# Performance work log

Hardware: AMD Instinct MI355X
Metric: run time of the kernel (lower is better)

Reference implementation:

```python
"""Two-layer hybrid residual trunk for a chunk-causal streaming encoder.

Each layer (Hymba-style parallel head groups, Gemma-2 sandwich norms):
  u      = RMSNorm_pre(x)
  proj   = u @ W_in   (one combined projection; columns partitioned into
           [MLA c_q | MLA c_kv | MLA shared rotary key | SSD z | SSD xBC | SSD dt])
  y_att  = multi-head latent attention (low-rank q and kv, decoupled rotary key),
           block-causal over chunks of CHUNK frames
  y_ssd  = Mamba-2 SSD mixer (grouped B/C, causal depthwise conv, chunked scan,
           SiLU gate + grouped RMSNorm)
  x      = x + RMSNorm_post( concat(y_att, y_ssd) @ W_out )
  x      = x + RMSNorm_post2( relu(RMSNorm_pre2(x) @ W_up)^2 @ W_down )

Inputs : x (BATCH, SEQ, D_MODEL) float32, positions (BATCH, SEQ) int32 absolute
         frame indices (stream offset + arange), per-layer parameters stacked on a
         leading DEPTH axis.
Output : (BATCH, SEQ, D_MODEL).
"""
import math
import jax, jax.numpy as jnp
from jax import lax

D_MODEL = 1024
BATCH = 8
SEQ = 8192
DEPTH = 2

CHUNK = 64
Q_BLOCK = 128
EPS = 1e-6

MLA_HEADS = 8
QK_NOPE_DIM = 64
QK_ROPE_DIM = 32
V_HEAD_DIM = 64
Q_LORA_RANK = 768
KV_LORA_RANK = 256
ROPE_THETA = 10000.0
MLA_WIDTH = MLA_HEADS * V_HEAD_DIM

SSD_HEADS = 8
SSD_HEAD_DIM = 64
SSD_INNER = SSD_HEADS * SSD_HEAD_DIM
SSD_GROUPS = 2
SSD_STATE = 128
CONV_WIDTH = 4
CONV_DIM = SSD_INNER + 2 * SSD_GROUPS * SSD_STATE

MIX_WIDTH = MLA_WIDTH + SSD_INNER
D_FF = 4 * D_MODEL
IN_PROJ_DIM = Q_LORA_RANK + KV_LORA_RANK + QK_ROPE_DIM + SSD_INNER + CONV_DIM + SSD_HEADS


def rms_norm(x, w):
    xf = x.astype(jnp.float32)
    xf = xf * lax.rsqrt(jnp.mean(xf * xf, axis=-1, keepdims=True) + EPS)
    return xf.astype(x.dtype) * w


def rope_tables(positions):
    inv_freq = ROPE_THETA ** (-jnp.arange(0, QK_ROPE_DIM, 2, dtype=jnp.float32) / QK_ROPE_DIM)
    ang = positions[..., None].astype(jnp.float32) * inv_freq
    return jnp.cos(ang), jnp.sin(ang)


def apply_rope(t, cos, sin):
    half = t.shape[-1] // 2
    t1 = t[..., :half].astype(jnp.float32)
    t2 = t[..., half:].astype(jnp.float32)
    return jnp.concatenate([t1 * cos - t2 * sin, t2 * cos + t1 * sin], axis=-1).astype(t.dtype)


def mla_mixer(c_q, c_kv, k_rope, cos, sin, q_norm_w, w_uq, kv_norm_w, w_ukv):
    """Multi-head latent attention with block-causal chunk mask. Returns (B, S, MLA_WIDTH)."""
    B, S, _ = c_q.shape
    q = (rms_norm(c_q, q_norm_w) @ w_uq).reshape(B, S, MLA_HEADS, QK_NOPE_DIM + QK_ROPE_DIM)
    q_nope = q[..., :QK_NOPE_DIM]
    q_rope = apply_rope(q[..., QK_NOPE_DIM:], cos[:, :, None], sin[:, :, None])
    k_rope = apply_rope(k_rope, cos, sin)
    kv = (rms_norm(c_kv, kv_norm_w) @ w_ukv).reshape(B, S, MLA_HEADS, QK_NOPE_DIM + V_HEAD_DIM)
    k_nope = kv[..., :QK_NOPE_DIM]
    v = kv[..., QK_NOPE_DIM:]
    scale = (QK_NOPE_DIM + QK_ROPE_DIM) ** -0.5
    nb = S // Q_BLOCK
    key_chunk = jnp.arange(S) // CHUNK

    def to_blocks(t):
        return jnp.moveaxis(t.reshape(B, nb, Q_BLOCK, *t.shape[2:]), 1, 0)

    def attend(args):
        blk, qn, qr = args
        s = (jnp.einsum("bqhd,bkhd->bhqk", qn, k_nope, preferred_element_type=jnp.float32)
             + jnp.einsum("bqhr,bkr->bhqk", qr, k_rope, preferred_element_type=jnp.float32)) * scale
        q_chunk = (blk * Q_BLOCK + jnp.arange(Q_BLOCK)) // CHUNK
        allowed = key_chunk[None, :] <= q_chunk[:, None]
        s = jnp.where(allowed[None, None], s, -jnp.inf)
        p = jax.nn.softmax(s, axis=-1).astype(v.dtype)
        return jnp.einsum("bhqk,bkhd->bqhd", p, v)

    o = lax.map(attend, (jnp.arange(nb), to_blocks(q_nope), to_blocks(q_rope)))
    return jnp.moveaxis(o, 0, 1).reshape(B, S, MLA_WIDTH)


def causal_depthwise_conv(x, w, b):
    """x (B, S, C), w (CONV_WIDTH, C), b (C,); left-padded causal depthwise conv."""
    S = x.shape[1]
    xp = jnp.pad(x, ((0, 0), (CONV_WIDTH - 1, 0), (0, 0)))
    y = xp[:, 0:S] * w[0]
    for k in range(1, CONV_WIDTH):
        y = y + xp[:, k:k + S] * w[k]
    return y + b


def segsum(a):
    """a (..., L) -> (..., L, L) with out[i, j] = sum_{j<t<=i} a[t] for i>=j else -inf."""
    L = a.shape[-1]
    cs = jnp.cumsum(a, axis=-1)
    diff = cs[..., :, None] - cs[..., None, :]
    tril = jnp.tril(jnp.ones((L, L), dtype=bool))
    return jnp.where(tril, diff, -jnp.inf)


def ssd_chunked(x, dt, A, Bm, Cm):
    """Mamba-2 SSD. x (B,S,H,P), dt (B,S,H), A (H,), Bm/Cm (B,S,G,N); all float32."""
    Bsz, S, H, P = x.shape
    nc = S // CHUNK
    rep = H // SSD_GROUPS
    xdt = (x * dt[..., None]).reshape(Bsz, nc, CHUNK, H, P)
    a = jnp.transpose((dt * A).reshape(Bsz, nc, CHUNK, H), (0, 3, 1, 2))
    Bh = jnp.repeat(Bm, rep, axis=2).reshape(Bsz, nc, CHUNK, H, SSD_STATE)
    Ch = jnp.repeat(Cm, rep, axis=2).reshape(Bsz, nc, CHUNK, H, SSD_STATE)
    a_cs = jnp.cumsum(a, axis=-1)
    decay_in = jnp.exp(segsum(a))
    scores = jnp.einsum("bclhn,bcshn->bhcls", Ch, Bh) * decay_in
    y_diag = jnp.einsum("bhcls,bcshp->bclhp", scores, xdt)
    decay_states = jnp.exp(a_cs[..., -1:] - a_cs)
    states = jnp.einsum("bcshn,bhcs,bcshp->bchpn", Bh, decay_states, xdt)
    chunk_decay = jnp.exp(a_cs[..., -1])

    def step(h, inp):
        st, dec = inp
        return h * dec[..., None, None] + st, h

    init = jnp.zeros((Bsz, H, P, SSD_STATE), dtype=x.dtype)
    _, prev = lax.scan(step, init, (jnp.moveaxis(states, 1, 0), jnp.moveaxis(chunk_decay, 2, 0)))
    prev = jnp.moveaxis(prev, 0, 1)
    y_off = jnp.einsum("bclhn,bchpn,bhcl->bclhp", Ch, prev, jnp.exp(a_cs))
    return (y_diag + y_off).reshape(Bsz, S, H, P)


def ssd_mixer(z, xbc, dt_raw, conv_w, conv_b, dt_bias, a_log, d_skip, ssd_norm_w):
    """Mamba-2 SSD head group. Returns (B, S, SSD_INNER)."""
    B, S, _ = z.shape
    out_dtype = z.dtype
    xbc = jax.nn.silu(causal_depthwise_conv(xbc, conv_w, conv_b)).astype(jnp.float32)
    xs = xbc[..., :SSD_INNER].reshape(B, S, SSD_HEADS, SSD_HEAD_DIM)
    Bm = xbc[..., SSD_INNER:SSD_INNER + SSD_GROUPS * SSD_STATE].reshape(B, S, SSD_GROUPS, SSD_STATE)
    Cm = xbc[..., SSD_INNER + SSD_GROUPS * SSD_STATE:].reshape(B, S, SSD_GROUPS, SSD_STATE)
    dt = jax.nn.softplus(dt_raw.astype(jnp.float32) + dt_bias.astype(jnp.float32))
    A = -jnp.exp(a_log.astype(jnp.float32))
    y = ssd_chunked(xs, dt, A, Bm, Cm) + d_skip.astype(jnp.float32)[:, None] * xs
    y = y.reshape(B, S, SSD_INNER) * jax.nn.silu(z.astype(jnp.float32))
    yg = y.reshape(B, S, SSD_GROUPS, SSD_INNER // SSD_GROUPS)
    yg = yg * lax.rsqrt(jnp.mean(yg * yg, axis=-1, keepdims=True) + EPS)
    return (yg.reshape(B, S, SSD_INNER) * ssd_norm_w.astype(jnp.float32)).astype(out_dtype)


def setup_inputs(seed: int = 0) -> dict:
    key = jax.random.key(seed)
    ks = jax.random.split(key, 24)
    f32 = jnp.float32

    def normal(k, shape, scale):
        return jax.random.normal(k, shape, f32) * scale

    def gain(k, shape):
        return 1.0 + 0.02 * jax.random.normal(k, shape, f32)

    x = jax.random.normal(ks[0], (BATCH, SEQ, D_MODEL), f32)
    offset = jax.random.randint(ks[1], (BATCH, 1), 0, 4096, dtype=jnp.int32)
    positions = (offset + jnp.arange(SEQ, dtype=jnp.int32)[None, :]).astype(jnp.int32)
    dt0 = jnp.exp(jax.random.uniform(ks[2], (DEPTH, SSD_HEADS), f32)
                  * (math.log(0.1) - math.log(0.001)) + math.log(0.001))
    dt_bias = dt0 + jnp.log(-jnp.expm1(-dt0))
    a_log = jnp.log(jax.random.uniform(ks[3], (DEPTH, SSD_HEADS), f32, minval=1.0, maxval=16.0))
    return {
        "x": x,
        "positions": positions,
        "pre_mix_norm": gain(ks[4], (DEPTH, D_MODEL)),
        "w_in": normal(ks[5], (DEPTH, D_MODEL, IN_PROJ_DIM), D_MODEL ** -0.5),
        "q_norm": gain(ks[6], (DEPTH, Q_LORA_RANK)),
        "w_uq": normal(ks[7], (DEPTH, Q_LORA_RANK, MLA_HEADS * (QK_NOPE_DIM + QK_ROPE_DIM)), Q_LORA_RANK ** -0.5),
        "kv_norm": gain(ks[8], (DEPTH, KV_LORA_RANK)),
        "w_ukv": normal(ks[9], (DEPTH, KV_LORA_RANK, MLA_HEADS * (QK_NOPE_DIM + V_HEAD_DIM)), KV_LORA_RANK ** -0.5),
        "conv_w": normal(ks[10], (DEPTH, CONV_WIDTH, CONV_DIM), CONV_WIDTH ** -0.5),
        "conv_b": normal(ks[11], (DEPTH, CONV_DIM), 0.01),
        "dt_bias": dt_bias,
        "a_log": a_log,
        "d_skip": gain(ks[12], (DEPTH, SSD_HEADS)),
        "ssd_norm": gain(ks[13], (DEPTH, SSD_INNER)),
        "w_out": normal(ks[14], (DEPTH, MIX_WIDTH, D_MODEL), MIX_WIDTH ** -0.5),
        "post_mix_norm": gain(ks[15], (DEPTH, D_MODEL)),
        "pre_mlp_norm": gain(ks[16], (DEPTH, D_MODEL)),
        "w_up": normal(ks[17], (DEPTH, D_MODEL, D_FF), D_MODEL ** -0.5),
        "w_down": normal(ks[18], (DEPTH, D_FF, D_MODEL), D_FF ** -0.5),
        "post_mlp_norm": gain(ks[19], (DEPTH, D_MODEL)),
    }


def reference(x, positions, pre_mix_norm, w_in, q_norm, w_uq, kv_norm, w_ukv, conv_w, conv_b,
              dt_bias, a_log, d_skip, ssd_norm, w_out, post_mix_norm, pre_mlp_norm, w_up,
              w_down, post_mlp_norm):
    cos, sin = rope_tables(positions)
    s1 = Q_LORA_RANK
    s2 = s1 + KV_LORA_RANK
    s3 = s2 + QK_ROPE_DIM
    s4 = s3 + SSD_INNER
    s5 = s4 + CONV_DIM
    h = x
    for l in range(DEPTH):
        u = rms_norm(h, pre_mix_norm[l])
        proj = u @ w_in[l]
        c_q, c_kv, k_rope = proj[..., :s1], proj[..., s1:s2], proj[..., s2:s3]
        z, xbc, dt_raw = proj[..., s3:s4], proj[..., s4:s5], proj[..., s5:]
        y_att = mla_mixer(c_q, c_kv, k_rope, cos, sin, q_norm[l], w_uq[l], kv_norm[l], w_ukv[l])
        y_ssd = ssd_mixer(z, xbc, dt_raw, conv_w[l], conv_b[l], dt_bias[l], a_log[l], d_skip[l], ssd_norm[l])
        mixed = jnp.concatenate([y_att, y_ssd], axis=-1) @ w_out[l]
        h = h + rms_norm(mixed, post_mix_norm[l])
        m = rms_norm(h, pre_mlp_norm[l])
        m = jnp.square(jax.nn.relu(m @ w_up[l])) @ w_down[l]
        h = h + rms_norm(m, post_mlp_norm[l])
    return h
```

## Files before the change

### kernel.hip

```cpp
#include <hip/hip_runtime.h>
#include <hip/hip_cooperative_groups.h>
#include <cstdio>
#include <cstdint>
namespace cg = cooperative_groups;

#ifndef MK_COOP
#define MK_COOP 1
#endif

#ifndef PH_MASK
#define PH_MASK 0x1fff
#endif
#define LAS __attribute__((address_space(3)))
typedef unsigned short bf16_t;
typedef short bf16x8 __attribute__((ext_vector_type(8)));
typedef short s16x4 __attribute__((ext_vector_type(4)));
typedef float f32x4 __attribute__((ext_vector_type(4)));
typedef float f32x16 __attribute__((ext_vector_type(16)));
typedef unsigned u32x4 __attribute__((ext_vector_type(4)));
typedef unsigned u32x2 __attribute__((ext_vector_type(2)));
typedef float f32x2_t __attribute__((ext_vector_type(2)));
typedef __bf16 bf16x2_t __attribute__((ext_vector_type(2)));

constexpr int BATCH = 8, SEQ = 8192, DM = 1024, T = BATCH * SEQ;
// ... 133 lines not shown
            PG8_WAIT_L(8); PG8_BAR; PG8_WAIT_L(0); PG8_MMA(0, 0, At, B0); PG8_BAR; PG8_SCHED;
            PG8_LDB(B1, 0, 1); PG8_STAGE(PG8_SB(0, 0), b2, voffB);
            PG8_BAR; PG8_WAIT_L(0); PG8_MMA(0, 1, At, B1); PG8_BAR;
            PG8_LDA(At, 0, 1); PG8_STAGE(PG8_SA(0, 0), a2, voffA);
            PG8_BAR; PG8_WAIT_L(0); PG8_MMA(1, 0, At, B0); PG8_BAR; PG8_SCHED;
            PG8_STAGE(PG8_SB(0, 1), b2 + hstep, voffB);
            PG8_WAIT_V(6); PG8_BAR; PG8_MMA(1, 1, At, B1); PG8_BAR;
            PG8_LDB(B0, 1, 0); PG8_SCHED; PG8_LDA(At, 1, 0); PG8_STAGE(PG8_SA(0, 1), a2 + hstep, voffA);
            PG8_WAIT_L(8); PG8_BAR; PG8_WAIT_L(0); PG8_MMA(0, 0, At, B0); PG8_BAR; PG8_SCHED;
            PG8_LDB(B1, 1, 1); PG8_STAGE(PG8_SB(1, 0), b3, voffB);
            PG8_BAR; PG8_WAIT_L(0); PG8_MMA(0, 1, At, B1); PG8_BAR;
            PG8_LDA(At, 1, 1); PG8_STAGE(PG8_SA(1, 0), a3, voffA);
            PG8_BAR; PG8_WAIT_L(0); PG8_MMA(1, 0, At, B0); PG8_BAR; PG8_SCHED;
            PG8_STAGE(PG8_SB(1, 1), b3 + hstep, voffB);
            PG8_WAIT_V(6); PG8_BAR; PG8_MMA(1, 1, At, B1); PG8_BAR;
            }
        }
        if constexpr (ALIGN_EPI) { if (wr == 0) PG8_BAR; }
        E(acc, cur, wr, wc, fr, fq); S.done(cur);
        if (!has_next) break;
#pragma unroll
        for (int a = 0; a < 2; ++a)
#pragma unroll
            for (int b = 0; b < 2; ++b)
#pragma unroll
                for (int m = 0; m < 4; ++m)
#pragma unroll
                    for (int n = 0; n < 2; ++n) acc[a][b][m][n] = (f32x4){0.f, 0.f, 0.f, 0.f};
        cur = nxt; cA = nA; cB = nB; ++ui;
        if constexpr (ALIGN_EPI) { if (wr == 1) PG8_BAR; }
    }
    PG8_WAIT_V(0);
    if constexpr (!ALIGN_EPI) { if (wr == 0) PG8_BAR; }
    PG8_BAR;
#undef PG8_SA
#undef PG8_SB
#undef PG8_STAGE
#undef PG8_LDA
#undef PG8_LDB
#undef PG8_MMA
#undef PG8_WAIT_V
#undef PG8_WAIT_L
#undef PG8_BAR
#undef PG8_SCHED
}
}

enum { M_INPROJ = 0, M_Q = 1, M_KV = 2, M_OUT = 3, M_UP = 4 };
__device__ __forceinline__ void st_bf4(bf16_t* p, f32x4 v) { u32x2 w; w.x = pk2(v[0], v[1]); w.y = pk2(v[2], v[3]); *(u32x2*)p = w; }
__device__ __forceinline__ float dot4(f32x4 v) { return (v[0] * v[0] + v[1] * v[1]) + (v[2] * v[2] + v[3] * v[3]); }
__device__ __forceinline__ float softplusf(float x) { return x > 20.f ? x : log1pf(__expf(x)); }

__device__ __forceinline__ void st_bf8(bf16_t* p, f32x4 a, f32x4 b) { u32x4 w; w.x = pk2(a[0], a[1]); w.y = pk2(a[2], a[3]); w.z = pk2(b[0], b[1]); w.w = pk2(b[2], b[3]); *(u32x4*)p = w; }
__device__ __forceinline__ f32x4 shfl32_4(f32x4 v) { f32x4 r; r[0] = __shfl_xor(v[0], 32); r[1] = __shfl_xor(v[1], 32); r[2] = __shfl_xor(v[2], 32); r[3] = __shfl_xor(v[3], 32); return r; }
__device__ __forceinline__ void rope_perm(f32x4& v0, f32x4& v1, const float* COS, const float* SIN, int row, int fq) {
    const f32x4 p0 = shfl32_4(v0), p1 = shfl32_4(v1);
    const int i0 = 8 * (fq & 1);
    const f32x4 c0 = *(const f32x4*)(COS + (size_t)row * 16 + i0), c1 = *(const f32x4*)(COS + (size_t)row * 16 + i0 + 4);
    const f32x4 s0 = *(const f32x4*)(SIN + (size_t)row * 16 + i0), s1 = *(const f32x4*)(SIN + (size_t)row * 16 + i0 + 4);
    if (fq < 2) { v0 = v0 * c0 - p0 * s0; v1 = v1 * c1 - p1 * s1; }
    else        { v0 = v0 * c0 + p0 * s0; v1 = v1 * c1 + p1 * s1; }
}

template <int MODE> struct Epi {
    static constexpr bool PERM = true, AFTER_DRAIN = false;
    WsPtrs P; const float* dtb; bf16_t* dst;
    __device__ __forceinline__ void operator()(const f32x4 (&acc)[2][2][4][2], const pg8::Unit& u, int wr, int wc, int fr, int fq) const {
        const int pn = u.pn;
        const int rowb = u.pm * 256 + wr * 64 + fr;
#pragma unroll
        for (int ai = 0; ai < 2; ++ai)
#pragma unroll
            for (int m = 0; m < 4; ++m) {
                const int row = rowb + ai * 128 + m * 16;
                if constexpr (MODE == M_INPROJ) {
                    const float rstd = rsqrtf(P.SSQH()[row] * (1.f / 1024.f) + EPS);
                    if (pn < 10) {
                        bf16_t* d; int ld, colt;
                        if (pn < 3) { d = P.CQ(); ld = 768; colt = pn * 256; } else if (pn == 3) { d = P.CKV(); ld = 256; colt = 0; }
                        else if (pn < 6) { d = P.Z(); ld = 512; colt = (pn - 4) * 256; } else { d = P.XBC(); ld = 1024; colt = (pn - 6) * 256; }
                        bf16_t* rp = d + (size_t)row * ld + colt + wc * 32 + 8 * fq;
                        float ss = 0.f;
#pragma unroll
                        for (int bj = 0; bj < 2; ++bj) { const f32x4 v0 = acc[ai][bj][m][0] * rstd, v1 = acc[ai][bj][m][1] * rstd; if (pn < 4) ss += dot4(v0) + dot4(v1); st_bf8(rp + bj * 128, v0, v1); }
                        if (pn < 4) { ss += __shfl_xor(ss, 16); ss += __shfl_xor(ss, 32);
                            if (fq == 0) { if (pn < 3) P.SSQQ()[(size_t)row * 12 + pn * 4 + wc] = ss; else P.SSQKV()[(size_t)row * 4 + wc] = ss; } }
                    } else {
                        if (wc == 0) {
                            f32x4 v0 = acc[ai][0][m][0] * rstd, v1 = acc[ai][0][m][1] * rstd;
                            rope_perm(v0, v1, P.COS(), P.SIN(), row, fq);
                            st_bf8(P.KR() + (size_t)row * 32 + 8 * fq, v0, v1);
                        } else if (wc == 1) {
                            if (fq == 0) { const f32x4 v0 = acc[ai][0][m][0] * rstd, v1 = acc[ai][0][m][1] * rstd; f32x4 o0, o1;
#pragma unroll
                                for (int j = 0; j < 4; ++j) { o0[j] = softplusf(v0[j] + dtb[j]); o1[j] = softplusf(v1[j] + dtb[4 + j]); }
                                *(f32x4*)(P.DT() + (size_t)row * 8) = o0; *(f32x4*)(P.DT() + (size_t)row * 8 + 4) = o1; }
                        }
                    }
                    asm volatile("" ::: "memory");
                } else if constexpr (MODE == M_Q) {
                    const f32x4 s0 = *(const f32x4*)(P.SSQQ() + (size_t)row * 12), s1 = *(const f32x4*)(P.SSQQ() + (size_t)row * 12 + 4), s2 = *(const f32x4*)(P.SSQQ() + (size_t)row * 12 + 8);
                    const float ssq = ((s0[0] + s0[1]) + (s0[2] + s0[3])) + ((s1[0] + s1[1]) + (s1[2] + s1[3])) + ((s2[0] + s2[1]) + (s2[2] + s2[3]));
                    const float rstd = rsqrtf(ssq * (1.f / 768.f) + EPS) * QSCALE;
#pragma unroll
                    for (int bj = 0; bj < 2; ++bj) {
                        const int gcol = pn * 256 + bj * 128 + wc * 32;
                        f32x4 v0 = acc[ai][bj][m][0] * rstd, v1 = acc[ai][bj][m][1] * rstd;
                        if ((gcol % 96) == 64) rope_perm(v0, v1, P.COS(), P.SIN(), row, fq);
                        st_bf8(P.Q() + (size_t)row * 768 + gcol + 8 * fq, v0, v1);
                    }
                } else if constexpr (MODE == M_KV) {
                    const f32x4 s0 = *(const f32x4*)(P.SSQKV() + (size_t)row * 4);
                    const float rstd = rsqrtf(((s0[0] + s0[1]) + (s0[2] + s0[3])) * (1.f / 256.f) + EPS);
                    if (wc < 2) {
                        char* kb_ = (char*)P.KN() + (size_t)(pn * 128) * 2;
                        const unsigned off = ((unsigned)row * 512u + (unsigned)(wc * 32 + 8 * fq)) * 2u;
#pragma unroll
                        for (int bj = 0; bj < 2; ++bj) st_bf8((bf16_t*)(kb_ + (off + (unsigned)(bj * 64) * 2u)), acc[ai][bj][m][0] * rstd, acc[ai][bj][m][1] * rstd);
                    } else {
                        const int b = (u.pm * 256) >> 13;
                        char* vb_ = (char*)P.VT() + ((size_t)((b * 8 + pn * 2) * 64 + (wc - 2) * 32)) * SEQ * 2;
                        const unsigned off = ((unsigned)(8 * fq) * (unsigned)SEQ + (unsigned)(row & (SEQ - 1))) * 2u;
#pragma unroll
                        for (int bj = 0; bj < 2; ++bj)
#pragma unroll
                            for (int n = 0; n < 2; ++n) { const f32x4 v = acc[ai][bj][m][n] * rstd;
#pragma unroll
                                for (int j = 0; j < 4; ++j)
                                    *(bf16_t*)(vb_ + (off + (unsigned)((bj * 64 + n * 4 + j) * SEQ) * 2u)) = (bf16_t)(pk2(v[j], 0.f) & 0xffffu); }
                    }
                    asm volatile("" ::: "memory");
                } else if constexpr (MODE == M_OUT) {
                    bf16_t* rp = dst + (size_t)row * 1024 + pn * 256 + wc * 32 + 8 * fq;
                    float ss = 0.f;
#pragma unroll
                    for (int bj = 0; bj < 2; ++bj) { const f32x4 v0 = acc[ai][bj][m][0], v1 = acc[ai][bj][m][1]; ss += dot4(v0) + dot4(v1); st_bf8(rp + bj * 128, v0, v1); }
                    ss += __shfl_xor(ss, 16); ss += __shfl_xor(ss, 32);
                    if (fq == 0) P.SSQO()[(size_t)row * 16 + pn * 4 + wc] = ss;
                } else {
                    const float rstd = rsqrtf(P.SSQH()[row] * (1.f / 1024.f) + EPS);
                    bf16_t* rp = P.HID() + (size_t)row * DFF + pn * 256 + wc * 32 + 8 * fq;
#pragma unroll
                    for (int bj = 0; bj < 2; ++bj) {
                        f32x4 v0 = acc[ai][bj][m][0] * rstd, v1 = acc[ai][bj][m][1] * rstd;
#pragma unroll
                        for (int j = 0; j < 4; ++j) { float r0, r1; asm("v_max_f32_e32 %0, 0, %1" : "=v"(r0) : "v"(v0[j])); asm("v_max_f32_e32 %0, 0, %1" : "=v"(r1) : "v"(v1[j])); v0[j] = r0; v1[j] = r1; }
                        v0 = v0 * v0; v1 = v1 * v1;
                        u32x4 w_; w_.x = pk2(v0[0], v0[1]); w_.y = pk2(v0[2], v0[3]); w_.z = pk2(v1[0], v1[1]); w_.w = pk2(v1[2], v1[3]);
                        __builtin_nontemporal_store(w_, (u32x4*)(rp + bj * 128));
                    }
                }
            }
    }
};

__device__ __forceinline__ float wave_sum(float v) {
#pragma unroll
    for (int o = 1; o < 64; o <<= 1) v += __shfl_xor(v, o);
    return v;
}
__device__ __forceinline__ void transpose_item(const float* W, int K, int N, bf16_t* WT, const float* nw, int mapmode, LAS float* scr, int item, int lane) {
    const int nblk = (N + 31) / 32, kb = item / nblk, nb = item % nblk, k0 = 64 * kb, n0 = 32 * nb;
#pragma unroll
    for (int i = 0; i < 8; ++i) { const int kk = 8 * i + (lane >> 3); const int n = n0 + 4 * (lane & 7);
        f32x4 v = (n < N) ? *(const f32x4*)(W + (size_t)(k0 + kk) * N + n) : (f32x4){0.f, 0.f, 0.f, 0.f}; if (nw) v = v * nw[k0 + kk];
        LAS float* d = scr + kk * 33 + 4 * (lane & 7); d[0] = v[0]; d[1] = v[1]; d[2] = v[2]; d[3] = v[3]; }
    asm volatile("s_waitcnt lgkmcnt(0)" ::: "memory");
    const int c = lane & 7;
#pragma unroll
    for (int j = 0; j < 4; ++j) { const int nl = (lane >> 3) + 8 * j; const int n = n0 + nl; const LAS float* s = scr + (8 * c) * 33 + nl;
        if (n < N) {
            int row = n;
            if (mapmode) { if (n >= 1024 && n < 1056) row = 2560 + (n - 1024); else if (n >= 1056 && n < 2592) row = n - 32; }
            u32x4 o; o.x = pk2(s[0 * 33], s[1 * 33]); o.y = pk2(s[2 * 33], s[3 * 33]); o.z = pk2(s[4 * 33], s[5 * 33]); o.w = pk2(s[6 * 33], s[7 * 33]);
            *(u32x4*)(WT + (size_t)row * K + k0 + 8 * c) = o; } }
    asm volatile("s_waitcnt lgkmcnt(0)" ::: "memory");
}

__constant__ float c_invf[16] = {1.0f, 0.5623413324356079f, 0.3162277638912201f, 0.17782793939113617f, 0.10000000149011612f, 0.05623413249850273f, 0.03162277489900589f, 0.017782794311642647f,
    0.009999999776482582f, 0.005623413249850273f, 0.003162277629598975f, 0.0017782794311642647f, 0.0010000000474974513f, 0.000562341301701963f, 0.0003162277571391314f, 0.00017782794020604342f};

struct Params { const float* in[20]; float* out; unsigned char* ws; int ph_lo, ph_hi; };
typedef const __attribute__((address_space(4))) Params* KP;
__device__ __forceinline__ KP kargs() { KP q = (KP)__builtin_amdgcn_kernarg_segment_ptr(); asm volatile("" : "+s"(q)); return q; }

__device__ __forceinline__ void phase_prep(KP pk, const WsPtrs& P, LAS unsigned char* lds, int vcu, int G) {
    const int tid = tid_opaque(), lane = tid & 63, wave = __builtin_amdgcn_readfirstlane(tid >> 6);
    LAS float* scr = (LAS float*)(lds + wave * 8448);
    const int gw = vcu * 8 + wave, NGW = G * 8;
    constexpr int I_IN = 16 * 82, I_UQ = 12 * 24, I_UKV = 4 * 32, I_OUT = 16 * 32, I_UP = 16 * 128, I_DN = 64 * 32, I_L = I_IN + I_UQ + I_UKV + I_OUT + I_UP + I_DN;
    for (int it = gw; it < NLAYER * I_L; it += NGW) {
        const int l = it / I_L; int r = it % I_L;
        unsigned char* wb = pk->ws + (size_t)l * W_LSTRIDE;
        if (r < I_IN) { transpose_item(pk->in[3] + (size_t)l * 1024 * NPROJ_SRC, 1024, NPROJ_SRC, (bf16_t*)(wb + W_IN), pk->in[2] + l * 1024, 1, scr, r, lane); continue; } r -= I_IN;
        if (r < I_UQ) { transpose_item(pk->in[5] + (size_t)l * 768 * 768, 768, 768, (bf16_t*)(wb + W_UQ), pk->in[4] + l * 768, 0, scr, r, lane); continue; } r -= I_UQ;
        if (r < I_UKV) { transpose_item(pk->in[7] + (size_t)l * 256 * 1024, 256, 1024, (bf16_t*)(wb + W_UKV), pk->in[6] + l * 256, 0, scr, r, lane); continue; } r -= I_UKV;
        if (r < I_OUT) { transpose_item(pk->in[14] + (size_t)l * 1024 * 1024, 1024, 1024, (bf16_t*)(wb + W_OUT), nullptr, 0, scr, r, lane); continue; } r -= I_OUT;
        if (r < I_UP) { transpose_item(pk->in[17] + (size_t)l * 1024 * 4096, 1024, 4096, (bf16_t*)(wb + W_UP), pk->in[16] + l * 1024, 0, scr, r, lane); continue; } r -= I_UP;
        transpose_item(pk->in[18] + (size_t)l * 4096 * 1024, 4096, 1024, (bf16_t*)(wb + W_DN), nullptr, 0, scr, r, lane);
    }
    { const int gt = vcu * 512 + tid, NT_ = G * 512; constexpr int NZ16 = 216 * 1024 * 2 / 16;
      for (int i = gt; i < NLAYER * NZ16; i += NT_) { const int l = i / NZ16, r = i % NZ16;
          *(u32x4*)(pk->ws + (size_t)l * W_LSTRIDE + W_IN + (size_t)2600 * 1024 * 2 + (size_t)r * 16) = (u32x4){0u, 0u, 0u, 0u}; } }
    { const int gt = vcu * 512 + tid, NT_ = G * 512; const int* pos = (const int*)pk->in[1];
      for (int i = gt; i < T * 16; i += NT_) { const int t = i >> 4, k = i & 15;
          const float ang = (float)pos[t] * c_invf[k];
          double rev = (double)ang * 0.15915494309189535; rev -= __builtin_rint(rev); const float fr = (float)rev;
          P.COS()[i] = __builtin_amdgcn_cosf(fr); P.SIN()[i] = __builtin_amdgcn_sinf(fr); } }
    for (int row = gw; row < T; row += NGW) {
        const f32x4* xr = (const f32x4*)(pk->in[0] + (size_t)row * DM) + lane; float ss = 0.f;
        u32x2* ob = (u32x2*)(P.HB() + (size_t)row * DM) + lane;
#pragma unroll
        for (int j = 0; j < 4; ++j) { const f32x4 v = __builtin_nontemporal_load(xr + 64 * j); ss += dot4(v); u32x2 w; w.x = pk2(v[0], v[1]); w.y = pk2(v[2], v[3]); ob[64 * j] = w; }
        ss = wave_sum(ss); if (lane == 0) P.SSQH()[row] = ss;
    }
}

template <bool IN_F32, bool OUT_F32>
__device__ __forceinline__ void phase_residual(const float* hin32, float* hout32, const bf16_t* mix, const float* nw, const WsPtrs& P, int vcu, int G) {
    const int tid = tid_opaque(), lane = tid & 63, wave = __builtin_amdgcn_readfirstlane(tid >> 6);
    const int gw = vcu * 8 + wave, NGW = G * 8;
    if constexpr (!IN_F32 && !OUT_F32) {
        f32x4 wa[2], wb[2];
#pragma unroll
        for (int j = 0; j < 2; ++j) { wa[j] = *(const f32x4*)(nw + 8 * lane + 512 * j); wb[j] = *(const f32x4*)(nw + 8 * lane + 512 * j + 4); }
        for (int row0 = gw; row0 < T; row0 += 2 * NGW) {
            float sq[2]; u32x4 hw[2][2], mw[2][2];
#pragma unroll
            for (int k = 0; k < 2; ++k) { const int row = row0 + k * NGW;
                sq[k] = P.SSQO()[(size_t)row * 16 + (lane & 15)];
// ... 173 lines not shown
#pragma unroll
        for (int off = 1; off < 64; off <<= 1) { const float t = __shfl_up(a, off); if (lane >= off) a += t; }
        ((LAS float*)(lds + SL_ACS))[w * 64 + lane] = a; ((LAS float*)(lds + SL_DTL))[w * 64 + lane] = dtv;
        if (write_cdec && lane == 63) P.CDEC()[(size_t)bc * 8 + head] = __expf(a);
    }
}

#define SSD_BAR() do { asm volatile("s_waitcnt lgkmcnt(0)" ::: "memory"); __builtin_amdgcn_s_barrier(); asm volatile("" ::: "memory"); } while (0)
struct ConvIn { float wk[4][8]; float bs[8]; u32x4 raw[11]; };
__device__ __forceinline__ void ssd_conv_load(ConvIn& ci, const WsPtrs& P, const float* cw, const float* cb, size_t t0, int c, int g, int tid) {
    const int cg_ = tid & 63, rb = tid >> 6;
    const int col = cg_ < 32 ? g * 256 + cg_ * 8 : (cg_ < 48 ? 512 + g * 128 + (cg_ - 32) * 8 : 768 + g * 128 + (cg_ - 48) * 8);
    const bf16_t* src = P.XBC() + t0 * 1024 + col;
#pragma unroll
    for (int i = 0; i < 11; ++i) { const int lr = 8 * rb - 3 + i;
        if (lr < 0 && c == 0) ci.raw[i] = (u32x4){0u, 0u, 0u, 0u}; else ci.raw[i] = *(const u32x4*)(src + (ptrdiff_t)lr * 1024); }
#pragma unroll
    for (int k = 0; k < 4; ++k) { const f32x4 a = *(const f32x4*)(cw + k * 1024 + col), b2 = *(const f32x4*)(cw + k * 1024 + col + 4);
#pragma unroll
        for (int e = 0; e < 4; ++e) { ci.wk[k][e] = a[e]; ci.wk[k][4 + e] = b2[e]; } }
    { const f32x4 a = *(const f32x4*)(cb + col), b2 = *(const f32x4*)(cb + col + 4);
#pragma unroll
      for (int e = 0; e < 4; ++e) { ci.bs[e] = a[e]; ci.bs[4 + e] = b2[e]; } }
}
template <int MODE>
__device__ __forceinline__ void ssd_conv_compute(const ConvIn& ci, LAS unsigned char* lds, int tid) {
    const int cg_ = tid & 63, rb = tid >> 6;
    if (MODE == 1 && cg_ >= 48) return;
    const LAS float* ACS = (const LAS float*)(lds + SL_ACS); const LAS float* DTL = (const LAS float*)(lds + SL_DTL);
    const int hh = cg_ >> 3;
    LAS unsigned char* base; int pitch;
    if (cg_ < 32) { base = lds + SL_XT + cg_ * 16; pitch = XR_PITCH; }
    else if (cg_ < 48) { base = lds + SL_B + (cg_ - 32) * 16; pitch = (MODE == 1) ? B1_PITCH : BC_PITCH; }
    else { base = lds + SL_C + (cg_ - 48) * 16; pitch = BC_PITCH; }
#pragma unroll
    for (int r = 0; r < 8; ++r) {
        const int s0 = 8 * rb + r;
        float o[8];
#pragma unroll
        for (int e2 = 0; e2 < 4; ++e2) {
            f32x2_t a2 = {ci.bs[2 * e2], ci.bs[2 * e2 + 1]};
#pragma unroll
            for (int k = 0; k < 4; ++k) { const unsigned wd = ci.raw[r + k][e2]; const f32x2_t x2 = {bflo(wd), bfhi(wd)}; const f32x2_t w2 = {ci.wk[k][2 * e2], ci.wk[k][2 * e2 + 1]}; a2 = x2 * w2 + a2; }
            const f32x2_t n2 = a2 * (-1.4426950408889634f);
            f32x2_t d2; d2.x = __builtin_amdgcn_exp2f(n2.x); d2.y = __builtin_amdgcn_exp2f(n2.y); d2 = d2 + 1.0f;
            f32x2_t r2; r2.x = __builtin_amdgcn_rcpf(d2.x); r2.y = __builtin_amdgcn_rcpf(d2.y);
            const f32x2_t o2 = a2 * r2; o[2 * e2] = o2.x; o[2 * e2 + 1] = o2.y;
        }
        float wgt = 1.f;
        if (MODE == 1 && cg_ < 32) wgt = DTL[hh * 64 + s0] * __expf(ACS[hh * 64 + 63] - ACS[hh * 64 + s0]);
        *(LAS u32x4*)(base + s0 * pitch) = (u32x4){pk2(o[0] * wgt, o[1] * wgt), pk2(o[2] * wgt, o[3] * wgt), pk2(o[4] * wgt, o[5] * wgt), pk2(o[6] * wgt, o[7] * wgt)};
    }
}

__device__ __forceinline__ void ssd_s1_unit(LAS unsigned char* lds, const WsPtrs& P, const float* cw, const float* cb, const float* a_log, int u) {
    const int g = u & 1, c = (u >> 1) & 127, b = u >> 8;
    const int tid = tid_opaque(), lane = tid & 63, w = __builtin_amdgcn_readfirstlane(tid >> 6), r = lane & 15, q4 = lane >> 4;
    const size_t t0 = (size_t)b * SEQ + c * 64;
    ConvIn ci; ssd_conv_load(ci, P, cw, cb, t0, c, g, tid);
    ssd_scan_dt(lds, P, a_log, t0, g, b * NCHUNK + c, true);
    __syncthreads();
    ssd_conv_compute<1>(ci, lds, tid);
    __syncthreads();
    const int hh = w >> 1;
    bf16_t* sb = P.STATES() + ((size_t)((b * NCHUNK + c) * 8 + 4 * g + hh)) * 64 * 128;
#pragma unroll
    for (int pt2 = 0; pt2 < 2; ++pt2) {
        const int pt = 2 * (w & 1) + pt2;
        bf16x8 xb[2];
#pragma unroll
        for (int ks = 0; ks < 2; ++ks) xb[ks] = tr_frag(lds + SL_XT, XR_PITCH, 32 * ks, (hh * 64 + 16 * pt) * 2, lane);
#pragma unroll
        for (int nt = 0; nt < 8; ++nt) {
            f32x4 acc = {0.f, 0.f, 0.f, 0.f};
#pragma unroll
            for (int ks = 0; ks < 2; ++ks) { const bf16x8 bt = tr_frag(lds + SL_B, B1_PITCH, 32 * ks, (16 * nt) * 2, lane); acc = MFMA16(bt, xb[ks], acc); }
            st_bf4(sb + (size_t)(16 * pt + r) * 128 + 16 * nt + 4 * q4, acc);
        }
    }
    SSD_BAR();
}

__device__ __forceinline__ void ssd_s2(const WsPtrs& P, int vcu, int G) {
    for (int e = vcu * 512 + tid_opaque(); e < BATCH * 8 * 64 * 32; e += G * 512) {
        const int n4 = e & 31, pp = (e >> 5) & 63, h = (e >> 11) & 7, b = e >> 14;
        bf16_t* base = P.STATES() + ((size_t)(b * NCHUNK) * 8 + h) * 8192 + pp * 128 + n4 * 4;
        const float* dec = P.CDEC() + (size_t)(b * NCHUNK) * 8 + h;
        float h0 = 0.f, h1 = 0.f, h2 = 0.f, h3 = 0.f;
        for (int c0 = 0; c0 < NCHUNK; c0 += 16) {
            u32x2 st[16]; float d[16];
#pragma unroll
            for (int i = 0; i < 16; ++i) { st[i] = *(const u32x2*)(base + (size_t)(c0 + i) * 65536); d[i] = dec[(c0 + i) * 8]; }
            asm volatile("" ::: "memory");
#pragma unroll
            for (int i = 0; i < 16; ++i) {
                u32x2 o; o.x = pk2(h0, h1); o.y = pk2(h2, h3); *(u32x2*)(base + (size_t)(c0 + i) * 65536) = o;
                h0 = h0 * d[i] + bflo(st[i].x); h1 = h1 * d[i] + bfhi(st[i].x); h2 = h2 * d[i] + bflo(st[i].y); h3 = h3 * d[i] + bfhi(st[i].y);
            }
            asm volatile("" ::: "memory");
        }
    }
}

__device__ __forceinline__ void ssd_s3_unit(LAS unsigned char* lds, const WsPtrs& P, const float* cw, const float* cb, const float* a_log, const float* dskip, const float* nrm, int u) {
    const int g = u & 1, c = (u >> 1) & 127, b = u >> 8;
    const int tid = tid_opaque(), lane = tid & 63, w = __builtin_amdgcn_readfirstlane(tid >> 6), r = lane & 15, q4 = lane >> 4;
    const size_t t0 = (size_t)b * SEQ + c * 64;
    ConvIn ci; ssd_conv_load(ci, P, cw, cb, t0, c, g, tid);
    u32x2 zw[2][4];
    { const int hh_ = w >> 1;
#pragma unroll
      for (int a = 0; a < 2; ++a)
#pragma unroll
          for (int pt = 0; pt < 4; ++pt) zw[a][pt] = *(const u32x2*)(P.Z() + (t0 + 16 * (2 * (w & 1) + a) + r) * 512 + (4 * g + hh_) * 64 + 16 * pt + 4 * q4); }
    ssd_scan_dt(lds, P, a_log, t0, g, 0, false);
    __syncthreads();
    ssd_conv_compute<3>(ci, lds, tid);
    bf16x8 pvf[4][4];
    { const bf16_t* pb = P.STATES() + ((size_t)((b * NCHUNK + c) * 8 + 4 * g + (w >> 1))) * 8192;
#pragma unroll
      for (int ks = 0; ks < 4; ++ks)
#pragma unroll
          for (int pt = 0; pt < 4; ++pt) pvf[ks][pt] = *(const bf16x8*)(pb + (size_t)(16 * pt + r) * 128 + ks * 32 + q4 * 8); }
    __syncthreads();
    const LAS float* ACS = (const LAS float*)(lds + SL_ACS); const LAS float* DTL = (const LAS float*)(lds + SL_DTL);
    {
        const int lt = w >> 1;
#pragma unroll
        for (int s2 = 0; s2 < 2; ++s2) {
            const int st = 2 * (w & 1) + s2;
            f32x4 gacc = {0.f, 0.f, 0.f, 0.f};
            if (st <= lt) {
#pragma unroll
                for (int ks = 0; ks < 4; ++ks) {
                    const bf16x8 ca = *(const LAS bf16x8*)(lds + SL_C + (16 * lt + r) * BC_PITCH + ks * 64 + q4 * 16);
                    const bf16x8 bb = *(const LAS bf16x8*)(lds + SL_B + (16 * st + r) * BC_PITCH + ks * 64 + q4 * 16);
                    gacc = MFMA16(bb, ca, gacc);
                }
            }
            const int l = 16 * lt + r, sb = 16 * st + 4 * q4;
#pragma unroll
            for (int hh = 0; hh < 4; ++hh) {
                const float al = ACS[hh * 64 + l];
                const f32x4 as = *(const LAS f32x4*)(ACS + hh * 64 + sb), ds = *(const LAS f32x4*)(DTL + hh * 64 + sb);
                f32x4 v;
#pragma unroll
                for (int i = 0; i < 4; ++i) v[i] = (l >= sb + i) ? gacc[i] * __expf(al - as[i]) * ds[i] : 0.f;
                *(LAS u32x2*)(lds + SL_S + hh * S_HEAD + l * S_PITCH + sb * 2) = (u32x2){pk2(v[0], v[1]), pk2(v[2], v[3])};
            }
        }
    }
    __syncthreads();
    const int hh = w >> 1, head = 4 * g + hh;
    f32x4 acc[2][4];
#pragma unroll
    for (int a = 0; a < 2; ++a)
#pragma unroll
        for (int pt = 0; pt < 4; ++pt) acc[a][pt] = (f32x4){0.f, 0.f, 0.f, 0.f};
    {
#pragma unroll
        for (int ks = 0; ks < 4; ++ks) {
            bf16x8 ca[2];
#pragma unroll
            for (int a = 0; a < 2; ++a) ca[a] = *(const LAS bf16x8*)(lds + SL_C + (16 * (2 * (w & 1) + a) + r) * BC_PITCH + ks * 64 + q4 * 16);
#pragma unroll
            for (int pt = 0; pt < 4; ++pt) {
                const bf16x8 pv = pvf[ks][pt];
#pragma unroll
                for (int a = 0; a < 2; ++a) acc[a][pt] = MFMA16(pv, ca[a], acc[a][pt]);
            }
        }
#pragma unroll
        for (int a = 0; a < 2; ++a) {
            const float sc = __expf(ACS[hh * 64 + 16 * (2 * (w & 1) + a) + r]);
#pragma unroll
            for (int pt = 0; pt < 4; ++pt) acc[a][pt] *= sc;
        }
    }
#pragma unroll
    for (int ks = 0; ks < 2; ++ks) {
// ... 57 lines not shown
__device__ __forceinline__ unsigned xb_ld(unsigned* p)              { return __hip_atomic_load(p, __ATOMIC_RELAXED, __HIP_MEMORY_SCOPE_AGENT); }
__device__ __forceinline__ unsigned xb_add(unsigned* p, unsigned v) { return __hip_atomic_fetch_add(p, v, __ATOMIC_RELAXED, __HIP_MEMORY_SCOPE_AGENT); }
__device__ __forceinline__ unsigned xb_xcc_id() { return (unsigned)__builtin_amdgcn_s_getreg((3 << 11) | 20) & 0xFu; }
#define XB_SPIN(cond, bar) do { unsigned _sp = 0; while (cond) { __builtin_amdgcn_s_sleep(1); \
    if ((++_sp & 255u) == 0u) { if (xb_ld(&(bar)[XB_TMO])) break; if (_sp > XB_SPIN_CAP) { atomicAdd(&(bar)[XB_TMO], 1u); break; } } } } while (0)
struct XcdBarrier { unsigned* bar; unsigned x; volatile LAS unsigned* st; };
__device__ __forceinline__ XcdBarrier xcd_barrier_post(unsigned* bar, volatile LAS unsigned* st) {
    XcdBarrier b; b.bar = bar; b.x = xb_xcc_id(); b.st = st;
    if (threadIdx.x == 0) (void)xb_add(&bar[XB_XCNT(b.x)], 1u);
    return b;
}
__device__ __forceinline__ void xcd_barrier_complete(unsigned* bar, unsigned x, unsigned& nloc, unsigned& nx) {
    const unsigned G = gridDim.x * gridDim.y * gridDim.z;
    unsigned sum, cnt, mine, sp = 0u;
    for (;;) {
        sum = 0u; cnt = 0u; mine = 0u;
#pragma unroll
        for (unsigned j = 0; j < 16; ++j) { const unsigned c = xb_ld(&bar[XB_XCNT(j)]); sum += c; cnt += (c > 0u) ? 1u : 0u; mine = (j == x) ? c : mine; }
        if (sum == G) break;
        __builtin_amdgcn_s_sleep(1);
        if ((++sp & 255u) == 0u) { if (xb_ld(&bar[XB_TMO])) break; if (sp > XB_SPIN_CAP) { atomicAdd(&bar[XB_TMO], 1u); break; } }
    }
    nloc = mine > 0u ? mine : 1u; nx = cnt > 0u ? cnt : 1u;
}
__device__ __forceinline__ void xcd_barrier(const XcdBarrier& b) {
    asm volatile("s_waitcnt vmcnt(0)" ::: "memory");
    __syncthreads();
    if (threadIdx.x == 0) {
        unsigned* bar = b.bar;
        __builtin_amdgcn_s_waitcnt(0);
        unsigned nloc = b.st[0], nx = b.st[1];
        if (nloc == 0u) { xcd_barrier_complete(bar, b.x, nloc, nx); b.st[0] = nloc; b.st[1] = nx; }
        const unsigned old = xb_add(&bar[XB_XSUB(b.x)], 1u);
        const unsigned gen = old / nloc;
        if (old + 1u == (gen + 1u) * nloc) {
            __builtin_amdgcn_fence(__ATOMIC_RELEASE, "agent");
            asm volatile("s_waitcnt vmcnt(0)" ::: "memory");
            const unsigned og = xb_add(&bar[XB_TOP], 1u);
            const unsigned tg = og / nx;
            if (og + 1u == (tg + 1u) * nx) xb_add(&bar[XB_TOPGEN], 1u);
            else XB_SPIN(xb_ld(&bar[XB_TOPGEN]) == tg, bar);
            __builtin_amdgcn_fence(__ATOMIC_ACQUIRE, "agent");
            xb_add(&bar[XB_XGEN(b.x)], 1u);
            asm volatile("s_waitcnt vmcnt(0)" ::: "memory");
        } else {
            XB_SPIN(xb_ld(&bar[XB_XGEN(b.x)]) == gen, bar);
            __builtin_amdgcn_fence(__ATOMIC_ACQUIRE, "agent");
            asm volatile("s_waitcnt vmcnt(0)" ::: "memory");
        }
    }
    __syncthreads();
}

constexpr int PH_PER_LAYER = 9, N_PHASES = 1 + NLAYER * PH_PER_LAYER;

#define PH_BEGIN(k) if (ph_lo <= (k) && (k) < ph_hi) { KP pk = kargs(); WsPtrs P; P.ws = pk->ws; int G = gridDim.x, bx = blockIdx.x; asm volatile("" : "+s"(G), "+s"(bx)); \
        const int vcu = (G % 8 == 0) ? (bx % 8) * (G / 8) + bx / 8 : bx; (void)vcu; (void)bx;
#define PH_END(k) if ((k) + 1 < ph_hi) { if ((k) == 0) cg::this_grid().sync(); else xcd_barrier(xb); } }

__device__ __forceinline__ void run_layer(const int l, const int pb, const int ph_lo, const int ph_hi, LAS unsigned char* lds, const XcdBarrier& xb) {
    PH_BEGIN(pb + 0) {
        unsigned char* wb = P.ws + (size_t)l * W_LSTRIDE;
        pg8::Gemm g{P.HB(), (const bf16_t*)(wb + W_IN), T, NPROJ, 1024}; pg8::StaticOrder S; S.init(T, NPROJ, G, bx);
        Epi<M_INPROJ> E{P, pk->in[10] + l * 8, nullptr};
        pg8::gemm_phase<Epi<M_INPROJ>, pg8::StaticOrder, true, true>(lds, g, S, E);
    } PH_END(pb + 0)
    PH_BEGIN(pb + 1) {
        unsigned char* wb = P.ws + (size_t)l * W_LSTRIDE;
        pg8::Gemm g{P.CQ(), (const bf16_t*)(wb + W_UQ), T, 768, 768}; pg8::StaticOrder S; S.init(T, 768, G, bx);
        Epi<M_Q> E{P, nullptr, nullptr}; pg8::gemm_phase<Epi<M_Q>, pg8::StaticOrder, true, true>(lds, g, S, E);
    } }
    PH_BEGIN(pb + 1) {
        unsigned char* wb = P.ws + (size_t)l * W_LSTRIDE;
        pg8::Gemm g{P.CKV(), (const bf16_t*)(wb + W_UKV), T, 1024, 256}; pg8::StaticOrder S; S.init(T, 1024, G, bx);
        Epi<M_KV> E{P, nullptr, nullptr}; pg8::gemm_phase<Epi<M_KV>, pg8::StaticOrder, true, true>(lds, g, S, E);
    } }
    PH_BEGIN(pb + 1) {
        for (int u = vcu; u < BATCH * NCHUNK * 2; u += G) ssd_s1_unit(lds, P, pk->in[8] + l * 4096, pk->in[9] + l * 1024, pk->in[11] + l * 8, u);
    } PH_END(pb + 1)
    PH_BEGIN(pb + 2) {
        ssd_s2(P, vcu, G);
    } }
    PH_BEGIN(pb + 2) {
        for (int u = vcu + ((2047 - vcu) / G) * G; u >= 0; u -= G) { const int i = u >> 8, vv = u & 255, bh = vv >> 2, s = vv & 3, j = i >> 1;
            const int qb = (i & 1) ? 8 * j + 7 - s : 8 * j + s;
            attn_unit(lds, P, bh >> 3, bh & 7, qb); }
    } PH_END(pb + 2)
    PH_BEGIN(pb + 3) {
        for (int u = vcu; u < BATCH * NCHUNK * 2; u += G) ssd_s3_unit(lds, P, pk->in[8] + l * 4096, pk->in[9] + l * 1024, pk->in[11] + l * 8, pk->in[12] + l * 8, pk->in[13] + l * 512, u);
    } PH_END(pb + 3)
    PH_BEGIN(pb + 4) {
        unsigned char* wb = P.ws + (size_t)l * W_LSTRIDE;
        pg8::Gemm g{P.Y(), (const bf16_t*)(wb + W_OUT), T, 1024, 1024}; pg8::StaticOrder S; S.init(T, 1024, G, bx);
        Epi<M_OUT> E{P, nullptr, P.MIX()}; pg8::gemm_phase<Epi<M_OUT>, pg8::StaticOrder, true, true>(lds, g, S, E);
    } PH_END(pb + 4)
    PH_BEGIN(pb + 5) {
        phase_residual<false, false>(nullptr, nullptr, P.MIX(), pk->in[15] + l * 1024, P, vcu, G);
    } PH_END(pb + 5)
    PH_BEGIN(pb + 6) {
        unsigned char* wb = P.ws + (size_t)l * W_LSTRIDE;
        pg8::Gemm g{P.HB(), (const bf16_t*)(wb + W_UP), T, DFF, 1024}; pg8::StaticOrder S; S.init(T, DFF, G, bx);
        Epi<M_UP> E{P, nullptr, nullptr}; pg8::gemm_phase<Epi<M_UP>, pg8::StaticOrder, true, true>(lds, g, S, E);
    } PH_END(pb + 6)
    PH_BEGIN(pb + 7) {
        unsigned char* wb = P.ws + (size_t)l * W_LSTRIDE;
        pg8::Gemm g{P.HID(), (const bf16_t*)(wb + W_DN), T, 1024, DFF}; pg8::StaticOrder S; S.init(T, 1024, G, bx);
        Epi<M_OUT> E{P, nullptr, P.Y()}; pg8::gemm_phase<Epi<M_OUT>, pg8::StaticOrder, true, true>(lds, g, S, E);
    } PH_END(pb + 7)
    PH_BEGIN(pb + 8) {
        if (l == NLAYER - 1) phase_residual<false, true>(nullptr, pk->out, P.Y(), pk->in[19] + l * 1024, P, vcu, G);
        else phase_residual<false, false>(nullptr, nullptr, P.Y(), pk->in[19] + l * 1024, P, vcu, G);
    } PH_END(pb + 8)
}

__global__ void __launch_bounds__(512) fwd_kernel(Params p) {
    extern __shared__ __attribute__((aligned(16))) unsigned char lds_raw[];
    LAS unsigned char* lds = (LAS unsigned char*)lds_raw;
    const int ph_lo = p.ph_lo, ph_hi = p.ph_hi;
    { volatile LAS unsigned* misc = (volatile LAS unsigned*)(lds + LDS_MISC); if (threadIdx.x < 8) misc[threadIdx.x] = 0u; }
    __syncthreads();
    XcdBarrier xb; { KP pk0 = kargs(); xb = xcd_barrier_post((unsigned*)(pk0->ws + WS_BAR), (volatile LAS unsigned*)(lds + LDS_MISC)); }
    PH_BEGIN(0) {
        phase_prep(pk, P, lds, vcu, G);
    } PH_END(0)
    run_layer(0, 1, ph_lo, ph_hi, lds, xb);
    run_layer(1, 1 + PH_PER_LAYER, ph_lo, ph_hi, lds, xb);
}

extern "C" void kernel_launch(void* const* d_in, const int* in_sizes, int n_in, void* d_out, int out_size, void* d_ws, size_t ws_size, hipStream_t stream) {
    static int grid = 0;
    if (grid == 0) {
        if (n_in != 20 || out_size != T * DM || ws_size < WS_NEED) { fprintf(stderr, "kernel_launch: unexpected problem (n_in %d out %d ws %zu)\n", n_in, out_size, ws_size); grid = -1; return; }
        int dev = 0, cus = 0, per_cu = 0;
        hipGetDevice(&dev); hipDeviceGetAttribute(&cus, hipDeviceAttributeMultiprocessorCount, dev);
        if (hipFuncSetAttribute((const void*)fwd_kernel, hipFuncAttributeMaxDynamicSharedMemorySize, LDS_BYTES) != hipSuccess) { fprintf(stderr, "kernel_launch: hipFuncSetAttribute failed\n"); grid = -1; return; }
        if (hipOccupancyMaxActiveBlocksPerMultiprocessor(&per_cu, (const void*)fwd_kernel, 512, LDS_BYTES) != hipSuccess || per_cu < 1) { fprintf(stderr, "kernel_launch: occupancy query says %d\n", per_cu); per_cu = 1; }
        (void)hipGetLastError();
        grid = cus;
    }
    if (grid < 0) return;
    (void)hipMemsetAsync((char*)d_ws + WS_BAR, 0, 16384, stream);
    Params a{};
    for (int i = 0; i < 20; ++i) a.in[i] = (const float*)d_in[i];
    a.out = (float*)d_out; a.ws = (unsigned char*)d_ws;
#if MK_COOP
    a.ph_lo = 0; a.ph_hi = N_PHASES;
    void* args[] = {&a};
    hipError_t e = hipLaunchCooperativeKernel((const void*)fwd_kernel, dim3(grid), dim3(512), args, LDS_BYTES, stream);
    if (e != hipSuccess) fprintf(stderr, "cooperative launch failed: %s (grid %d)\n", hipGetErrorString(e), grid);
#else
    for (int ph = 0; ph < N_PHASES; ++ph) {
        a.ph_lo = ph; a.ph_hi = ph + 1;
        hipLaunchKernelGGL(fwd_kernel, dim3(grid), dim3(512), LDS_BYTES, stream, a);
    }
#endif
}
```

Baseline: 6.022 ms.

## Widen SSD state-passing vectors, reorder attention units, and tweak epilogues

Several unrelated edits land together. The SSD inter-chunk state scan now gives each thread 8 state elements with 128-bit loads and stores, using only 256 threads per block. Attention units are visited in forward order instead of reverse. The ReLU-square epilogue uses fmaxf instead of inline asm, and the in-proj epilogue computes the sum of squares unconditionally. Layer 0's post-mix residual now reads the original input x directly, which changes the residual data path. The reorder may affect load balance, and the residual change needs a matching producer to stay correct.

```diff
diff --git a/kernel.hip b/kernel.hip
--- a/kernel.hip
+++ b/kernel.hip
@@ -239,7 +239,7 @@
                         bf16_t* rp = d + (size_t)row * ld + colt + wc * 32 + 8 * fq;
                         float ss = 0.f;
 #pragma unroll
-                        for (int bj = 0; bj < 2; ++bj) { const f32x4 v0 = acc[ai][bj][m][0] * rstd, v1 = acc[ai][bj][m][1] * rstd; if (pn < 4) ss += dot4(v0) + dot4(v1); st_bf8(rp + bj * 128, v0, v1); }
+                        for (int bj = 0; bj < 2; ++bj) { const f32x4 v0 = acc[ai][bj][m][0] * rstd, v1 = acc[ai][bj][m][1] * rstd; ss += dot4(v0) + dot4(v1); st_bf8(rp + bj * 128, v0, v1); }
                         if (pn < 4) { ss += __shfl_xor(ss, 16); ss += __shfl_xor(ss, 32);
                             if (fq == 0) { if (pn < 3) P.SSQQ()[(size_t)row * 12 + pn * 4 + wc] = ss; else P.SSQKV()[(size_t)row * 4 + wc] = ss; } }
                     } else {
@@ -301,8 +301,7 @@
                     for (int bj = 0; bj < 2; ++bj) {
                         f32x4 v0 = acc[ai][bj][m][0] * rstd, v1 = acc[ai][bj][m][1] * rstd;
 #pragma unroll
-                        for (int j = 0; j < 4; ++j) { float r0, r1; asm("v_max_f32_e32 %0, 0, %1" : "=v"(r0) : "v"(v0[j])); asm("v_max_f32_e32 %0, 0, %1" : "=v"(r1) : "v"(v1[j])); v0[j] = r0; v1[j] = r1; }
-                        v0 = v0 * v0; v1 = v1 * v1;
+                        for (int j = 0; j < 4; ++j) { const float r0 = fmaxf(v0[j], 0.f), r1 = fmaxf(v1[j], 0.f); v0[j] = r0 * r0; v1[j] = r1 * r1; }
                         u32x4 w_; w_.x = pk2(v0[0], v0[1]); w_.y = pk2(v0[2], v0[3]); w_.z = pk2(v1[0], v1[1]); w_.w = pk2(v1[2], v1[3]);
                         __builtin_nontemporal_store(w_, (u32x4*)(rp + bj * 128));
                     }
@@ -642,20 +641,26 @@
 }
 
 __device__ __forceinline__ void ssd_s2(const WsPtrs& P, int vcu, int G) {
-    for (int e = vcu * 512 + tid_opaque(); e < BATCH * 8 * 64 * 32; e += G * 512) {
-        const int n4 = e & 31, pp = (e >> 5) & 63, h = (e >> 11) & 7, b = e >> 14;
-        bf16_t* base = P.STATES() + ((size_t)(b * NCHUNK) * 8 + h) * 8192 + pp * 128 + n4 * 4;
+    const int tid = tid_opaque();
+    if (tid >= 256) return;
+    for (int e = vcu * 256 + tid; e < BATCH * 8 * 64 * 16; e += G * 256) {
+        const int n8 = e & 15, pp = (e >> 4) & 63, h = (e >> 10) & 7, b = e >> 13;
+        bf16_t* base = P.STATES() + ((size_t)(b * NCHUNK) * 8 + h) * 8192 + pp * 128 + n8 * 8;
         const float* dec = P.CDEC() + (size_t)(b * NCHUNK) * 8 + h;
-        float h0 = 0.f, h1 = 0.f, h2 = 0.f, h3 = 0.f;
-        for (int c0 = 0; c0 < NCHUNK; c0 += 16) {
-            u32x2 st[16]; float d[16];
-#pragma unroll
-            for (int i = 0; i < 16; ++i) { st[i] = *(const u32x2*)(base + (size_t)(c0 + i) * 65536); d[i] = dec[(c0 + i) * 8]; }
+        float hs[8];
+#pragma unroll
+        for (int k = 0; k < 8; ++k) hs[k] = 0.f;
+        for (int c0 = 0; c0 < NCHUNK; c0 += 8) {
+            u32x4 st[8]; float d[8];
+#pragma unroll
+            for (int i = 0; i < 8; ++i) { st[i] = *(const u32x4*)(base + (size_t)(c0 + i) * 65536); d[i] = dec[(c0 + i) * 8]; }
             asm volatile("" ::: "memory");
 #pragma unroll
-            for (int i = 0; i < 16; ++i) {
-                u32x2 o; o.x = pk2(h0, h1); o.y = pk2(h2, h3); *(u32x2*)(base + (size_t)(c0 + i) * 65536) = o;
-                h0 = h0 * d[i] + bflo(st[i].x); h1 = h1 * d[i] + bfhi(st[i].x); h2 = h2 * d[i] + bflo(st[i].y); h3 = h3 * d[i] + bfhi(st[i].y);
+            for (int i = 0; i < 8; ++i) {
+                u32x4 o; o.x = pk2(hs[0], hs[1]); o.y = pk2(hs[2], hs[3]); o.z = pk2(hs[4], hs[5]); o.w = pk2(hs[6], hs[7]);
+                *(u32x4*)(base + (size_t)(c0 + i) * 65536) = o;
+                hs[0] = hs[0] * d[i] + bflo(st[i].x); hs[1] = hs[1] * d[i] + bfhi(st[i].x); hs[2] = hs[2] * d[i] + bflo(st[i].y); hs[3] = hs[3] * d[i] + bfhi(st[i].y);
+                hs[4] = hs[4] * d[i] + bflo(st[i].z); hs[5] = hs[5] * d[i] + bfhi(st[i].z); hs[6] = hs[6] * d[i] + bflo(st[i].w); hs[7] = hs[7] * d[i] + bfhi(st[i].w);
             }
             asm volatile("" ::: "memory");
         }
@@ -879,7 +884,7 @@
         ssd_s2(P, vcu, G);
     } }
     PH_BEGIN(pb + 2) {
-        for (int u = vcu + ((2047 - vcu) / G) * G; u >= 0; u -= G) { const int i = u >> 8, vv = u & 255, bh = vv >> 2, s = vv & 3, j = i >> 1;
+        for (int u = vcu; u < 2048; u += G) { const int i = u >> 8, vv = u & 255, bh = vv >> 2, s = vv & 3, j = i >> 1;
             const int qb = (i & 1) ? 8 * j + 7 - s : 8 * j + s;
             attn_unit(lds, P, bh >> 3, bh & 7, qb); }
     } PH_END(pb + 2)
@@ -892,7 +897,8 @@
         Epi<M_OUT> E{P, nullptr, P.MIX()}; pg8::gemm_phase<Epi<M_OUT>, pg8::StaticOrder, true, true>(lds, g, S, E);
     } PH_END(pb + 4)
     PH_BEGIN(pb + 5) {
-        phase_residual<false, false>(nullptr, nullptr, P.MIX(), pk->in[15] + l * 1024, P, vcu, G);
+        if (l == 0) phase_residual<true, false>(pk->in[0], nullptr, P.MIX(), pk->in[15] + l * 1024, P, vcu, G);
+        else phase_residual<false, false>(nullptr, nullptr, P.MIX(), pk->in[15] + l * 1024, P, vcu, G);
     } PH_END(pb + 5)
     PH_BEGIN(pb + 6) {
         unsigned char* wb = P.ws + (size_t)l * W_LSTRIDE;
```

New measurement: 5.981 ms. About the same (-0.7%).
